# Performance work log

Hardware: AMD Instinct MI355X
Metric: run time of the kernel (lower is better)

## Reference

```python
import jax, jax.numpy as jnp
from jax import lax

D_MODEL = 1024
BATCH = 8
SEQ = 2048
DEPTH = 1
DEC_BATCH = 128
DEC_SEQ = 4
PAST_LEN = 16384

N_META = 16
D_MIX = D_MODEL
D_TM = D_MIX // 2
TM_HEAD = 64
TM_HEADS = D_TM // TM_HEAD
DECAY_RANK = 64
AAA_RANK = 64
GATE_RANK = 128
D_TM_PROJ = 3 * D_TM + DECAY_RANK + AAA_RANK + GATE_RANK
D_LRU = D_MIX - D_TM
LRU_BLOCKS = 8
LRU_BLOCK = D_LRU // LRU_BLOCKS
LRU_CONV_W = 4
LRU_C = 8.0
D_IN_PROJ = D_TM_PROJ + 2 * D_LRU
D_FF = 3 * D_MODEL
FFN_CONV_W = 3
EPS = 1e-6
GN_EPS = 64e-5


def _rms(x, g):
    xf = x.astype(jnp.float32)
    y = xf * lax.rsqrt(jnp.mean(xf * xf, -1, keepdims=True) + EPS)
    return (y * g.astype(jnp.float32)).astype(x.dtype)


def _causal_dwconv(x, buf, w, b):
    width = w.shape[0]
    seq = x.shape[1]
    xc = jnp.concatenate([buf.astype(x.dtype), x], axis=1)
    y = b + xc[:, 0:seq] * w[0]
    for j in range(1, width):
        y = y + xc[:, j:j + seq] * w[j]
    return y.astype(x.dtype), xc[:, seq:]


def _rwkv7(u, shift_buf, s0, mu, w0, w_up, a0, a_up, g_up, k_k, k_a, r_k, gn_g, gn_b):
    f32 = jnp.float32
    bsz, seq = u.shape[0], u.shape[1]
    prev = jnp.concatenate([shift_buf[:, None].astype(u.dtype), u[:, :-1]], axis=1)
    um = (u + (prev - u) * mu).astype(f32)
    cuts = [D_TM, 2 * D_TM, 3 * D_TM, 3 * D_TM + DECAY_RANK, 3 * D_TM + DECAY_RANK + AAA_RANK]
    r, k, v, xw, xa, xg = jnp.split(um, cuts, axis=-1)
    w_log = -jax.nn.softplus(-(w0 + jnp.tanh(xw) @ w_up)) - 0.5
    decay = jnp.exp(-jnp.exp(w_log))
    a = jax.nn.sigmoid(a0 + xa @ a_up)
    g = jax.nn.sigmoid(xg) @ g_up
    kk = k * k_k
    k = k * (1.0 + (a - 1.0) * k_a)
    heads = lambda t: t.astype(f32).reshape(bsz, seq, TM_HEADS, TM_HEAD)
    rh, kh, vh, dh, ah, kkh = map(heads, (r, k, v, decay, a, kk))
    kkh = kkh * lax.rsqrt(jnp.maximum(jnp.sum(kkh * kkh, -1, keepdims=True), 1e-24))

    def step(s, inp):
        r_t, d_t, k_t, v_t, kk_t, a_t = inp
        s_kk = jnp.einsum('bhvk,bhk->bhv', s, kk_t)
        s = (s * d_t[:, :, None, :]
             - s_kk[..., None] * (kk_t * a_t)[:, :, None, :]
             + v_t[..., None] * k_t[:, :, None, :])
        return s, jnp.einsum('bhvk,bhk->bhv', s, r_t)

    xs = tuple(jnp.moveaxis(t, 1, 0) for t in (rh, dh, kh, vh, kkh, ah))
    s_new, ys = lax.scan(step, s0.astype(f32), xs)
    y = jnp.moveaxis(ys, 0, 1)
    mean = jnp.mean(y, -1, keepdims=True)
    var = jnp.mean(jnp.square(y - mean), -1, keepdims=True)
    y = ((y - mean) * lax.rsqrt(var + GN_EPS)).reshape(bsz, seq, D_TM) * gn_g + gn_b
    bonus = (jnp.sum(rh * kh * r_k, -1, keepdims=True) * vh).reshape(bsz, seq, D_TM)
    out = (y + bonus) * g
    return out.astype(u.dtype), u[:, -1], s_new


def _rglru(xb, gate, conv_buf, h0, pos, conv_w, conv_b, wa, ba, wx, bx, lam, out_g):
    f32 = jnp.float32
    bsz, seq = xb.shape[0], xb.shape[1]
    xc, new_buf = _causal_dwconv(xb, conv_buf, conv_w, conv_b)
    xcf = xc.astype(f32)
    blocks = xcf.reshape(bsz, seq, LRU_BLOCKS, LRU_BLOCK)
    r_g = jax.nn.sigmoid(jnp.einsum('blhi,hij->blhj', blocks, wa).reshape(bsz, seq, D_LRU) + ba)
    i_g = jax.nn.sigmoid(jnp.einsum('blhi,hij->blhj', blocks, wx).reshape(bsz, seq, D_LRU) + bx)
    log_a = -LRU_C * r_g * jax.nn.softplus(-lam.astype(f32))
    a = jnp.exp(log_a)
    mult = jnp.where((pos == 0)[None, :, None], 1.0, jnp.sqrt(-jnp.expm1(2.0 * log_a)))
    b = xcf * i_g * mult
    b = b.at[:, 0].add(a[:, 0] * h0.astype(f32))

    def comb(l, r):
        return (l[0] * r[0], r[0] * l[1] + r[1])

    _, h = lax.associative_scan(comb, (a, b), axis=1)
    y = _rms(h * jax.nn.gelu(gate.astype(f32)), out_g)
    return y.astype(xb.dtype), new_buf, h[:, -1]


def _layer(x, pos, tm_shift, tm_wkv, lru_conv, lru_h, ffn_conv, w):
    (norm1_g, w_in, tm_mu, tm_w0, tm_w_up, tm_a0, tm_a_up, tm_g_up, tm_k_k, tm_k_a, tm_r_k,
     tm_gn_g, tm_gn_b, lru_conv_w, lru_conv_b, lru_wa, lru_ba, lru_wx, lru_bx, lru_lambda,
     lru_out_g, w_out, norm2_g, ffn_w_up, ffn_w_gate, ffn_conv_w, ffn_conv_b, ffn_w_down) = w
    xn = _rms(x, norm1_g)
    u = jnp.einsum('bld,de->ble', xn, w_in)
    u_tm, u_lx, u_lg = jnp.split(u, [D_TM_PROJ, D_TM_PROJ + D_LRU], axis=-1)
    y_tm, new_shift, new_wkv = _rwkv7(u_tm, tm_shift, tm_wkv, tm_mu, tm_w0, tm_w_up, tm_a0, tm_a_up,
                                      tm_g_up, tm_k_k, tm_k_a, tm_r_k, tm_gn_g, tm_gn_b)
    y_lru, new_lconv, new_h = _rglru(u_lx, u_lg, lru_conv, lru_h, pos, lru_conv_w, lru_conv_b,
                                     lru_wa, lru_ba, lru_wx, lru_bx, lru_lambda, lru_out_g)
    x = x + jnp.einsum('ble,ed->bld', jnp.concatenate([y_tm, y_lru], axis=-1), w_out)
    xn = _rms(x, norm2_g)
    up = jnp.einsum('bld,df->blf', xn, ffn_w_up)
    upc, new_fconv = _causal_dwconv(up, ffn_conv, ffn_conv_w, ffn_conv_b)
    hid = jax.nn.gelu(upc) * jnp.einsum('bld,df->blf', xn, ffn_w_gate)
    x = x + jnp.einsum('blf,fd->bld', hid, ffn_w_down)
    return x, (new_shift, new_wkv, new_lconv, new_h, new_fconv)


def setup_inputs(seed: int = 0) -> dict:
    key = jax.random.key(seed)
    ks = iter(jax.random.split(key, 48))
    nrm = lambda shape, scale: scale * jax.random.normal(next(ks), shape, jnp.float32)
    uni = lambda shape, lo, hi: jax.random.uniform(next(ks), shape, jnp.float32, lo, hi)
    a_init = uni((DEPTH, D_LRU), 0.9, 0.999) ** (1.0 / LRU_C)
    lam = jnp.log(a_init) - jnp.log1p(-a_init)
    return {
        'x_prompt': nrm((BATCH, SEQ, D_MODEL), 1.0),
        'x_sample': nrm((DEC_BATCH, DEC_SEQ, D_MODEL), 1.0),
        'state_tm_shift': nrm((DEPTH, DEC_BATCH, D_TM_PROJ), 1.0),
        'state_tm_wkv': nrm((DEPTH, DEC_BATCH, TM_HEADS, TM_HEAD, TM_HEAD), 0.1),
        'state_lru_conv': nrm((DEPTH, DEC_BATCH, LRU_CONV_W - 1, D_LRU), 1.0),
        'state_lru_h': nrm((DEPTH, DEC_BATCH, D_LRU), 0.5),
        'state_ffn_conv': nrm((DEPTH, DEC_BATCH, FFN_CONV_W - 1, D_FF), 1.0),
        'meta_tokens': nrm((N_META, D_MODEL), 1.0),
        'norm1_g': 1.0 + nrm((DEPTH, D_MODEL), 0.01),
        'w_in': nrm((DEPTH, D_MODEL, D_IN_PROJ), D_MODEL ** -0.5),
        'tm_mu': uni((DEPTH, D_TM_PROJ), 0.0, 1.0),
        'tm_w0': uni((DEPTH, D_TM), -6.0, 1.0),
        'tm_w_up': nrm((DEPTH, DECAY_RANK, D_TM), 0.1),
        'tm_a0': nrm((DEPTH, D_TM), 0.1),
        'tm_a_up': nrm((DEPTH, AAA_RANK, D_TM), 0.1),
        'tm_g_up': nrm((DEPTH, GATE_RANK, D_TM), GATE_RANK ** -0.5),
        'tm_k_k': 0.85 + nrm((DEPTH, D_TM), 0.02),
        'tm_k_a': 1.0 + nrm((DEPTH, D_TM), 0.02),
        'tm_r_k': nrm((DEPTH, TM_HEADS, TM_HEAD), 0.1),
        'tm_gn_g': 1.0 + nrm((DEPTH, D_TM), 0.01),
        'tm_gn_b': nrm((DEPTH, D_TM), 0.01),
        'lru_conv_w': nrm((DEPTH, LRU_CONV_W, D_LRU), LRU_CONV_W ** -0.5),
        'lru_conv_b': nrm((DEPTH, D_LRU), 0.01),
        'lru_wa': nrm((DEPTH, LRU_BLOCKS, LRU_BLOCK, LRU_BLOCK), LRU_BLOCK ** -0.5),
        'lru_ba': nrm((DEPTH, D_LRU), 0.1),
        'lru_wx': nrm((DEPTH, LRU_BLOCKS, LRU_BLOCK, LRU_BLOCK), LRU_BLOCK ** -0.5),
        'lru_bx': nrm((DEPTH, D_LRU), 0.1),
        'lru_lambda': lam,
        'lru_out_g': 1.0 + nrm((DEPTH, D_LRU), 0.01),
        'w_out': nrm((DEPTH, D_MIX, D_MODEL), D_MIX ** -0.5),
        'norm2_g': 1.0 + nrm((DEPTH, D_MODEL), 0.01),
        'ffn_w_up': nrm((DEPTH, D_MODEL, D_FF), D_MODEL ** -0.5),
        'ffn_w_gate': nrm((DEPTH, D_MODEL, D_FF), D_MODEL ** -0.5),
        'ffn_conv_w': nrm((DEPTH, FFN_CONV_W, D_FF), FFN_CONV_W ** -0.5),
        'ffn_conv_b': nrm((DEPTH, D_FF), 0.01),
        'ffn_w_down': nrm((DEPTH, D_FF, D_MODEL), D_FF ** -0.5),
        'norm_f_g': 1.0 + nrm((D_MODEL,), 0.01),
    }


def reference(x_prompt, x_sample, state_tm_shift, state_tm_wkv, state_lru_conv, state_lru_h,
              state_ffn_conv, meta_tokens, norm1_g, w_in, tm_mu, tm_w0, tm_w_up, tm_a0, tm_a_up,
              tm_g_up, tm_k_k, tm_k_a, tm_r_k, tm_gn_g, tm_gn_b, lru_conv_w, lru_conv_b, lru_wa,
              lru_ba, lru_wx, lru_bx, lru_lambda, lru_out_g, w_out, norm2_g, ffn_w_up, ffn_w_gate,
              ffn_conv_w, ffn_conv_b, ffn_w_down, norm_f_g):
    f32 = jnp.float32
    bsz = x_prompt.shape[0]
    xp = jnp.concatenate(
        [jnp.broadcast_to(meta_tokens[None].astype(x_prompt.dtype), (bsz, N_META, D_MODEL)), x_prompt],
        axis=1)
    xs = x_sample
    pos_p = jnp.arange(xp.shape[1])
    pos_s = PAST_LEN + jnp.arange(xs.shape[1])
    z_shift = jnp.zeros((bsz, D_TM_PROJ), xp.dtype)
    z_wkv = jnp.zeros((bsz, TM_HEADS, TM_HEAD, TM_HEAD), f32)
    z_lconv = jnp.zeros((bsz, LRU_CONV_W - 1, D_LRU), xp.dtype)
    z_h = jnp.zeros((bsz, D_LRU), f32)
    z_fconv = jnp.zeros((bsz, FFN_CONV_W - 1, D_FF), xp.dtype)
    p_states = [[] for _ in range(5)]
    s_states = [[] for _ in range(5)]
    for l in range(DEPTH):
        w = (norm1_g[l], w_in[l], tm_mu[l], tm_w0[l], tm_w_up[l], tm_a0[l], tm_a_up[l], tm_g_up[l],
             tm_k_k[l], tm_k_a[l], tm_r_k[l], tm_gn_g[l], tm_gn_b[l], lru_conv_w[l], lru_conv_b[l],
             lru_wa[l], lru_ba[l], lru_wx[l], lru_bx[l], lru_lambda[l], lru_out_g[l], w_out[l],
             norm2_g[l], ffn_w_up[l], ffn_w_gate[l], ffn_conv_w[l], ffn_conv_b[l], ffn_w_down[l])
        xp, ps = _layer(xp, pos_p, z_shift, z_wkv, z_lconv, z_h, z_fconv, w)
        xs, ss = _layer(xs, pos_s, state_tm_shift[l], state_tm_wkv[l], state_lru_conv[l],
                        state_lru_h[l], state_ffn_conv[l], w)
        for i in range(5):
            p_states[i].append(ps[i])
            s_states[i].append(ss[i])
    y_prompt = _rms(xp, norm_f_g)[:, N_META:]
    y_sample = _rms(xs, norm_f_g)
    p_tm_shift, p_tm_wkv, p_lru_conv, p_lru_h, p_ffn_conv = [jnp.stack(s) for s in p_states]
    s_tm_shift, s_tm_wkv, s_lru_conv, s_lru_h, s_ffn_conv = [jnp.stack(s) for s in s_states]
    return (y_prompt, y_sample, p_tm_shift, p_tm_wkv, p_lru_conv, p_lru_h, p_ffn_conv,
            s_tm_shift, s_tm_wkv, s_lru_conv, s_lru_h, s_ffn_conv)
```

## Files before the change

kernel.hip:

```cpp
#include <hip/hip_runtime.h>
#include <hip/hip_cooperative_groups.h>
#include <cstdio>
#include <cstdint>
#include <cmath>
namespace pg8 {
#define PG8_LAS __attribute__((address_space(3)))
typedef unsigned short bf16_t;
typedef short bf16x8 __attribute__((ext_vector_type(8)));
typedef float f32x4 __attribute__((ext_vector_type(4)));
typedef unsigned u32x4 __attribute__((ext_vector_type(4)));
constexpr int BM = 256, BK = 64, HALF = 128, HTB = HALF * BK * 2  , STAGE_BYTES = 8 * HTB, NXCD = 8, WGM = 8;

__host__ __device__ __forceinline__ int lds_byte(int r, int c) { const int st = (r >> 4) * 2 + (c >> 5), rr = r & 15, cc = c & 31, ob = rr * 64 + cc * 2; return st * 1024 + (ob ^ (((ob >> 9) & 1) << 5)); }
__host__ __device__ __forceinline__ void stage_rc(int b, int& R, int& C) { const int st = b / 1024, sb = b % 1024, swz = sb ^ (((sb >> 9) & 1) << 5); R = (st >> 1) * 16 + swz / 64; C = (st & 1) * 32 + (swz % 64) / 2; }
__host__ __device__ __forceinline__ int perm32(int rho) { const int n = rho >> 4, i = rho & 15; return 8 * (i >> 2) + 4 * n + (i & 3); }

struct Unit { int pm, pn; };
struct Gemm { const bf16_t* A; const bf16_t* Bt; int M, N, K; };

struct StaticOrder {
    int nM, nN, nwg, G, c;
    __host__ __device__ void init(int M, int N, int G_, int c_) { nM = M / BM; nN = N / BM; nwg = nM * nN; G = G_; c = c_; }
    __host__ __device__ bool next(int i, Unit& u) const {
        const long L = (long)i * G + c; if (L >= nwg) return false;
        int wgid = (int)L; { const int q = nwg / NXCD, r = nwg % NXCD, xcd = wgid % NXCD, off = wgid / NXCD; wgid = (xcd < r ? xcd * (q + 1) : r * (q + 1) + (xcd - r) * q) + off; }
        const int nig = WGM * nN, gid = wgid / nig, fm = gid * WGM, gsz = (nM - fm) < WGM ? (nM - fm) : WGM;
        u.pm = fm + ((wgid % nig) % gsz); u.pn = (wgid % nig) / gsz; return true;
    }
    __device__ __forceinline__ void a_ready(const Unit&) const {}
    __device__ __forceinline__ void done(const Unit&) const {}
};

__device__ __forceinline__ unsigned cvt_pk_bf16(float lo, float hi) { unsigned r; asm volatile("v_cvt_pk_bf16_f32 %0, %1, %2" : "=v"(r) : "v"(lo), "v"(hi)); return r; }
typedef float f32x2 __attribute__((ext_vector_type(2)));
template <class Epi, class Sched, bool ALIGN_EPI = false, bool SP2 = false>
__device__ __forceinline__ void gemm_phase(PG8_LAS unsigned char* lds, const Gemm g, const Sched& S, const Epi& E) {
    const int tid = threadIdx.x, wid = __builtin_amdgcn_readfirstlane(tid >> 6), lane = tid & 63, wr = wid >> 2, wc = wid & 3, fr = lane & 15, fq = lane >> 4;
    const int K = g.K, nt = K / BK;
    unsigned voffA[2], voffB[2];
#pragma unroll
    for (int i = 0; i < 2; ++i) { int R, C; stage_rc(tid * 16 + i * 8192, R, C); const int Rb = Epi::PERM ? ((R & ~31) + perm32(R & 31)) : R;
        voffA[i] = (unsigned)(R * K + C) * 2u; voffB[i] = (unsigned)(Rb * K + C) * 2u; }
    const size_t kstep = (size_t)(BK * 2);
    const size_t hstep = (size_t)HALF * K * 2;
    const size_t tstep = 2 * hstep;
    const unsigned ldsw = (unsigned)wid * 1024u;
    const int aoff = lds_byte(wr * 64 + fr, fq * 8), boff = lds_byte(wc * 32 + fr, fq * 8);
#define PG8_SA(b, h) (((b) * 2 + (h)) * HTB)
#define PG8_SB(b, h) ((4 + (b) * 2 + (h)) * HTB)
#define PG8_STAGE(bufoff, gbase, voff) do { _Pragma("unroll") for (int _i = 0; _i < 2; ++_i) \
        __builtin_amdgcn_global_load_lds((const unsigned*)((const char*)(gbase) + (voff)[_i]), (PG8_LAS unsigned*)(lds + (bufoff) + ldsw + _i * 8192), 16, 0, 0); } while (0)
#define PG8_LDA(dst, b, h) do { _Pragma("unroll") for (int m = 0; m < 4; ++m) _Pragma("unroll") for (int k = 0; k < 2; ++k) dst[m][k] = *(const PG8_LAS bf16x8*)(lds + PG8_SA(b, h) + aoff + m * 2048 + k * 1024); } while (0)
#define PG8_LDB(dst, b, h) do { _Pragma("unroll") for (int n = 0; n < 2; ++n) _Pragma("unroll") for (int k = 0; k < 2; ++k) dst[n][k] = *(const PG8_LAS bf16x8*)(lds + PG8_SB(b, h) + boff + n * 2048 + k * 1024); } while (0)
#define PG8_MMA(ai, bj, At, Bt) do { __builtin_amdgcn_s_setprio(1); _Pragma("unroll") for (int m = 0; m < 4; ++m) _Pragma("unroll") for (int n = 0; n < 2; ++n) _Pragma("unroll") for (int k = 0; k < 2; ++k) \
        acc[ai][bj][m][n] = __builtin_amdgcn_mfma_f32_16x16x32_bf16(Bt[n][k], At[m][k], acc[ai][bj][m][n], 0, 0, 0); __builtin_amdgcn_s_setprio(0); } while (0)
#define PG8_WAIT_V(n) asm volatile("s_waitcnt vmcnt(" #n ")" ::: "memory")
#define PG8_WAIT_L(n) asm volatile("s_waitcnt lgkmcnt(" #n ")" ::: "memory")
#define PG8_BAR __builtin_amdgcn_s_barrier()
#define PG8_SCHED __builtin_amdgcn_sched_barrier(0)
    Unit cur, nxt; int ui = 0;
    if (!S.next(0, cur)) return;
    f32x4 acc[2][2][4][2];
#pragma unroll
    for (int a = 0; a < 2; ++a)
#pragma unroll
        for (int b = 0; b < 2; ++b)
#pragma unroll
            for (int m = 0; m < 4; ++m)
#pragma unroll
                for (int n = 0; n < 2; ++n) acc[a][b][m][n] = (f32x4){0.f, 0.f, 0.f, 0.f};
    bf16x8 At[4][2], B0[2][2], B1[2][2];
    const char* cA = (const char*)g.A + (size_t)cur.pm * tstep; const char* cB = (const char*)g.Bt + (size_t)cur.pn * tstep;
    S.a_ready(cur);
    if constexpr (SP2) {
        PG8_STAGE(PG8_SB(0, 0), cB, voffB); PG8_STAGE(PG8_SB(0, 1), cB + hstep, voffB); PG8_STAGE(PG8_SA(0, 0), cA, voffA); PG8_STAGE(PG8_SA(0, 1), cA + hstep, voffA);
        if (wr == 1) PG8_BAR;
        PG8_WAIT_V(2); PG8_BAR;
        PG8_STAGE(PG8_SB(1, 0), cB + kstep, voffB); PG8_STAGE(PG8_SA(1, 0), cA + kstep, voffA); PG8_STAGE(PG8_SB(1, 1), cB + hstep + kstep, voffB);
        PG8_WAIT_V(6); PG8_BAR;
    } else {
        PG8_STAGE(PG8_SB(0, 0), cB, voffB); PG8_STAGE(PG8_SA(0, 0), cA, voffA); PG8_STAGE(PG8_SB(0, 1), cB + hstep, voffB); PG8_STAGE(PG8_SA(0, 1), cA + hstep, voffA);
        if (wr == 1) PG8_BAR;
        PG8_WAIT_V(4); PG8_BAR;
        PG8_STAGE(PG8_SB(1, 0), cB + kstep, voffB); PG8_STAGE(PG8_SA(1, 0), cA + kstep, voffA); PG8_STAGE(PG8_SB(1, 1), cB + hstep + kstep, voffB);
        PG8_WAIT_V(6); PG8_BAR;
    }
    for (;;) {
        const bool has_next = S.next(ui + 1, nxt);
        const char* nA = has_next ? (const char*)g.A + (size_t)nxt.pm * tstep : cA; const char* nB = has_next ? (const char*)g.Bt + (size_t)nxt.pn * tstep : cB;
        for (int t = 0; t < nt; t += 2) {
            const bool last = (t == nt - 2);
            const char* a1 = cA + (size_t)(t + 1) * kstep;
            const char* a2 = last ? nA : cA + (size_t)(t + 2) * kstep; const char* b2 = last ? nB : cB + (size_t)(t + 2) * kstep;
            const char* a3 = a2 + kstep; const char* b3 = b2 + kstep;
            if (last && has_next) S.a_ready(nxt);
            if constexpr (SP2) {
            PG8_LDB(B0, 0, 0); PG8_LDB(B1, 0, 1); PG8_SCHED; PG8_LDA(At, 0, 0); PG8_STAGE(PG8_SA(1, 1), a1 + hstep, voffA);
            PG8_WAIT_V(8); PG8_WAIT_L(0); PG8_BAR; PG8_MMA(0, 0, At, B0); PG8_MMA(0, 1, At, B1); PG8_BAR; PG8_SCHED;
            PG8_LDA(At, 0, 1); PG8_STAGE(PG8_SB(0, 0), b2, voffB); PG8_STAGE(PG8_SB(0, 1), b2 + hstep, voffB); PG8_STAGE(PG8_SA(0, 0), a2, voffA);
            PG8_WAIT_V(8); PG8_WAIT_L(0); PG8_BAR; PG8_MMA(1, 0, At, B0); PG8_MMA(1, 1, At, B1); PG8_BAR; PG8_SCHED;
            PG8_LDB(B0, 1, 0); PG8_LDB(B1, 1, 1); PG8_SCHED; PG8_LDA(At, 1, 0); PG8_STAGE(PG8_SA(0, 1), a2 + hstep, voffA);
            PG8_WAIT_V(8); PG8_WAIT_L(0); PG8_BAR; PG8_MMA(0, 0, At, B0); PG8_MMA(0, 1, At, B1); PG8_BAR; PG8_SCHED;
            PG8_LDA(At, 1, 1); PG8_STAGE(PG8_SB(1, 0), b3, voffB); PG8_STAGE(PG8_SB(1, 1), b3 + hstep, voffB); PG8_STAGE(PG8_SA(1, 0), a3, voffA);
            PG8_WAIT_V(8); PG8_WAIT_L(0); PG8_BAR; PG8_MMA(1, 0, At, B0); PG8_MMA(1, 1, At, B1); PG8_BAR; PG8_SCHED;
            } else {
            PG8_LDB(B0, 0, 0); PG8_SCHED; PG8_LDA(At, 0, 0); PG8_STAGE(PG8_SA(1, 1), a1 + hstep, voffA);
            PG8_WAIT_L(8); PG8_BAR; PG8_WAIT_L(0); PG8_MMA(0, 0, At, B0); PG8_BAR; PG8_SCHED;
            PG8_LDB(B1, 0, 1); PG8_STAGE(PG8_SB(0, 0), b2, voffB);
            PG8_BAR; PG8_WAIT_L(0); PG8_MMA(0, 1, At, B1); PG8_BAR;
            PG8_LDA(At, 0, 1); PG8_STAGE(PG8_SA(0, 0), a2, voffA);
            PG8_BAR; PG8_WAIT_L(0); PG8_MMA(1, 0, At, B0); PG8_BAR; PG8_SCHED;
            PG8_STAGE(PG8_SB(0, 1), b2 + hstep, voffB);
            PG8_WAIT_V(6); PG8_BAR; PG8_MMA(1, 1, At, B1); PG8_BAR;
            PG8_LDB(B0, 1, 0); PG8_SCHED; PG8_LDA(At, 1, 0); PG8_STAGE(PG8_SA(0, 1), a2 + hstep, voffA);
            PG8_WAIT_L(8); PG8_BAR; PG8_WAIT_L(0); PG8_MMA(0, 0, At, B0); PG8_BAR; PG8_SCHED;
            PG8_LDB(B1, 1, 1); PG8_STAGE(PG8_SB(1, 0), b3, voffB);
            PG8_BAR; PG8_WAIT_L(0); PG8_MMA(0, 1, At, B1); PG8_BAR;
            PG8_LDA(At, 1, 1); PG8_STAGE(PG8_SA(1, 0), a3, voffA);
            PG8_BAR; PG8_WAIT_L(0); PG8_MMA(1, 0, At, B0); PG8_BAR; PG8_SCHED;
            PG8_STAGE(PG8_SB(1, 1), b3 + hstep, voffB);
            PG8_WAIT_V(6); PG8_BAR; PG8_MMA(1, 1, At, B1); PG8_BAR;
            }
// ... 181 lines not shown
#pragma unroll
                for (int bj = 0; bj < 2; ++bj) {
                    const int col = EPI_COL(bj);
                    float g[8], u0[8], p1[8], p2[8];
                    { const f32x4 v0 = acc[ai][bj][m][0] * rs, v1 = acc[ai][bj][m][1] * rs; g[0] = v0.x; g[1] = v0.y; g[2] = v0.z; g[3] = v0.w; g[4] = v1.x; g[5] = v1.y; g[6] = v1.z; g[7] = v1.w; }
                    unpack8(*(const u32x4*)(up + (size_t)row * DFF + col), u0);
                    if (r1 >= 0) unpack8(*(const u32x4*)(up + (size_t)r1 * DFF + col), p1);
                    else if (ri.kind == 1) { const float* s = stf + ((size_t)ri.b * 2 + (1 + ri.t)) * DFF + col; const f32x4 a = *(const f32x4*)s, b = *(const f32x4*)(s + 4);
                        p1[0] = a.x; p1[1] = a.y; p1[2] = a.z; p1[3] = a.w; p1[4] = b.x; p1[5] = b.y; p1[6] = b.z; p1[7] = b.w; }
                    else {
#pragma unroll
                        for (int i = 0; i < 8; ++i) p1[i] = 0.f; }
                    if (r2 >= 0) unpack8(*(const u32x4*)(up + (size_t)r2 * DFF + col), p2);
                    else if (ri.kind == 1) { const float* s = stf + ((size_t)ri.b * 2 + ri.t) * DFF + col; const f32x4 a = *(const f32x4*)s, b = *(const f32x4*)(s + 4);
                        p2[0] = a.x; p2[1] = a.y; p2[2] = a.z; p2[3] = a.w; p2[4] = b.x; p2[5] = b.y; p2[6] = b.z; p2[7] = b.w; }
                    else {
#pragma unroll
                        for (int i = 0; i < 8; ++i) p2[i] = 0.f; }
                    float o[8];
#pragma unroll
                    for (int h = 0; h < 2; ++h) {
                        const f32x4 w0 = *(const f32x4*)(cw + col + 4 * h), w1 = *(const f32x4*)(cw + DFF + col + 4 * h), w2 = *(const f32x4*)(cw + 2 * DFF + col + 4 * h), bb = *(const f32x4*)(cb + col + 4 * h);
#pragma unroll
                        for (int i = 0; i < 4; ++i) { const int e = 4 * h + i; const float c = bb[i] + w0[i] * p2[e] + w1[i] * p1[e] + w2[i] * u0[e]; o[e] = gelu_tanh(c) * g[e]; }
                    }
                    u32x4 w; w.x = pk2(o[0], o[1]); w.y = pk2(o[2], o[3]); w.z = pk2(o[4], o[5]); w.w = pk2(o[6], o[7]);
                    *(u32x4*)(hid + (size_t)row * DFF + col) = w;
                }
            }
    }
};
struct EpiDown {
    static constexpr bool PERM = true, AFTER_DRAIN = false;
    float* x; float* ssq;
    __device__ __forceinline__ void operator()(const f32x4 (&acc)[2][2][4][2], const pg8::Unit& u, int wr, int wc, int fr, int fq) const {
#pragma unroll
        for (int ai = 0; ai < 2; ++ai)
#pragma unroll
            for (int m = 0; m < 4; ++m) {
                const int row = EPI_ROW(ai, m);
                float s = 0.f;
#pragma unroll
                for (int bj = 0; bj < 2; ++bj) {
                    const int col = EPI_COL(bj);
                    float* p = x + (size_t)row * D + col;
                    const f32x4 v0 = acc[ai][bj][m][0] + *(const f32x4*)p, v1 = acc[ai][bj][m][1] + *(const f32x4*)(p + 4);
                    *(f32x4*)p = v0; *(f32x4*)(p + 4) = v1;
                    s += (v0.x * v0.x + v0.y * v0.y) + (v0.z * v0.z + v0.w * v0.w) + (v1.x * v1.x + v1.y * v1.y) + (v1.z * v1.z + v1.w * v1.w);
                }
                s += __shfl_xor(s, 16); s += __shfl_xor(s, 32);
                if (fq == 0) ssq[(size_t)row * 16 + u.pn * 4 + wc] = s;
            }
    }
};
struct EpiPlain {
    static constexpr bool PERM = true, AFTER_DRAIN = false;
    bf16* O; int ldc;
    __device__ __forceinline__ void operator()(const f32x4 (&acc)[2][2][4][2], const pg8::Unit& u, int wr, int wc, int fr, int fq) const {
#pragma unroll
        for (int ai = 0; ai < 2; ++ai)
#pragma unroll
            for (int m = 0; m < 4; ++m) {
                const int row = EPI_ROW(ai, m);
#pragma unroll
                for (int bj = 0; bj < 2; ++bj) {
                    const int col = EPI_COL(bj);
                    const f32x4 v0 = acc[ai][bj][m][0], v1 = acc[ai][bj][m][1];
                    u32x4 w; w.x = pk2(v0.x, v0.y); w.y = pk2(v0.z, v0.w); w.z = pk2(v1.x, v1.y); w.w = pk2(v1.z, v1.w);
                    *(u32x4*)(O + (size_t)row * ldc + col) = w;
                }
            }
    }
};

#define XB_TMO      128
#define XB_XCNT(j)  (256  + 64 * (j))
#define XB_XSUB(j)  (1280 + 64 * (j))
#define XB_XGEN(j)  (2304 + 64 * (j))
#define XB_TOP      3328
#define XB_TOPGEN   3392
#define XCD_BAR_WORDS 3456
#define XB_SPIN_CAP (1u << 22)
__device__ __forceinline__ unsigned xb_ld(unsigned* p)              { return __hip_atomic_load(p, __ATOMIC_RELAXED, __HIP_MEMORY_SCOPE_AGENT); }
__device__ __forceinline__ unsigned xb_add(unsigned* p, unsigned v) { return __hip_atomic_fetch_add(p, v, __ATOMIC_RELAXED, __HIP_MEMORY_SCOPE_AGENT); }
__device__ __forceinline__ unsigned xb_xcc_id() { return (unsigned)__builtin_amdgcn_s_getreg((3 << 11) | 20) & 0xFu; }
#define XB_SPIN(cond, bar) do { unsigned _sp = 0; while (cond) { __builtin_amdgcn_s_sleep(1); \
// ... 18 lines not shown
    nloc = mine > 0u ? mine : 1u; nx = cnt > 0u ? cnt : 1u;
}
__device__ __forceinline__ void xcd_barrier(const XcdBarrier& b) {
    asm volatile("s_waitcnt vmcnt(0)" ::: "memory");
    __syncthreads();
    if (threadIdx.x == 0) {
        unsigned* bar = b.bar;
        __builtin_amdgcn_s_waitcnt(0);
        unsigned nloc = b.st[0], nx = b.st[1];
        if (nloc == 0u) { xcd_barrier_complete(bar, b.x, nloc, nx); b.st[0] = nloc; b.st[1] = nx; }
        const unsigned old = xb_add(&bar[XB_XSUB(b.x)], 1u);
        const unsigned gen = old / nloc;
        if (old + 1u == (gen + 1u) * nloc) {
            __builtin_amdgcn_fence(__ATOMIC_RELEASE, "agent");
            asm volatile("s_waitcnt vmcnt(0)" ::: "memory");
            const unsigned og = xb_add(&bar[XB_TOP], 1u);
            const unsigned tg = og / nx;
            if (og + 1u == (tg + 1u) * nx) xb_add(&bar[XB_TOPGEN], 1u);
            else XB_SPIN(xb_ld(&bar[XB_TOPGEN]) == tg, bar);
            __builtin_amdgcn_fence(__ATOMIC_ACQUIRE, "agent");
            xb_add(&bar[XB_XGEN(b.x)], 1u);
            asm volatile("s_waitcnt vmcnt(0)" ::: "memory");
        } else {
            XB_SPIN(xb_ld(&bar[XB_XGEN(b.x)]) == gen, bar);
            __builtin_amdgcn_fence(__ATOMIC_ACQUIRE, "agent");
            asm volatile("s_waitcnt vmcnt(0)" ::: "memory");
        }
    }
    __syncthreads();
}

__device__ __forceinline__ void p0_transpose_item(const float* W, int K, int N, bf16* WT, const float* ksc, LAS float* scr, int item, int lane) {
    const int nblk = N / 32, kb = item / nblk, nb = item % nblk, k0 = 64 * kb, n0 = 32 * nb;
#pragma unroll 8
    for (int i = 0; i < 32; ++i) { const int kk = 2 * i + (lane >> 5); float v = W[(size_t)(k0 + kk) * N + n0 + (lane & 31)]; if (ksc) v *= ksc[k0 + kk]; scr[kk * 33 + (lane & 31)] = v; }
    asm volatile("s_waitcnt lgkmcnt(0)" ::: "memory");
    const int c = lane & 7;
#pragma unroll
    for (int j = 0; j < 4; ++j) { const int n = (lane >> 3) + 8 * j; const LAS float* s = scr + (8 * c) * 33 + n;
        u32x4 o; o.x = pk2(s[0 * 33], s[1 * 33]); o.y = pk2(s[2 * 33], s[3 * 33]); o.z = pk2(s[4 * 33], s[5 * 33]); o.w = pk2(s[6 * 33], s[7 * 33]);
        *(u32x4*)(WT + (size_t)(n0 + n) * K + k0 + 8 * c) = o; }
    asm volatile("s_waitcnt lgkmcnt(0)" ::: "memory");
}
__device__ __forceinline__ void phase_p0(const Args& A, LAS unsigned char* lds, int G) {
    const int tid = threadIdx.x, lane = tid & 63, wave = tid >> 6;
    LAS float* scr = (LAS float*)(lds + wave * 16384);
    const int gw = blockIdx.x * 8 + wave, NGW = G * 8;
    unsigned char* ws = A.ws;
    constexpr int I_IN = 16 * 88, I_OUT = 16 * 32, I_UPI = 16 * 96, I_DN = 48 * 32, NIT = I_IN + I_OUT + 2 * I_UPI + I_DN;
    for (int it = gw; it < NIT; it += NGW) {
        int r = it;
        if (r < I_IN) { p0_transpose_item(A.in[I_WIN], D, DIN, (bf16*)(ws + WS_WIN), nullptr, scr, r, lane); continue; } r -= I_IN;
        if (r < I_OUT) { p0_transpose_item(A.in[I_WOUT], D, D, (bf16*)((unsigned char*)A.out + DO_WOUT), nullptr, scr, r, lane); continue; } r -= I_OUT;
        if (r < I_UPI) { p0_transpose_item(A.in[I_FUP], D, DFF, (bf16*)(ws + WS_WUP), A.in[I_N2G], scr, r, lane); continue; } r -= I_UPI;
        if (r < I_UPI) { p0_transpose_item(A.in[I_FGATE], D, DFF, (bf16*)(ws + WS_WGATE), A.in[I_N2G], scr, r, lane); continue; } r -= I_UPI;
        p0_transpose_item(A.in[I_FDOWN], DFF, D, (bf16*)(ws + WS_WDOWN), nullptr, scr, r, lane);
    }
    const int gt = blockIdx.x * 512 + tid, NGT = G * 512;
    { bf16* BA = (bf16*)(ws + WS_BA); const float* wup = A.in[I_WUP]; const float* aup = A.in[I_AUP]; const float* gup = A.in[I_GUP];
      for (int e = gt; e < 1536 * 256; e += NGT) { const int n = e >> 8, k = e & 255; float v = 0.f;
          if (n < 512) { if (k < 64) v = wup[k * 512 + n]; }
          else if (n < 1024) { if (k >= 64 && k < 128) v = aup[(k - 64) * 512 + n - 512]; }
          else { if (k >= 128) v = gup[(k - 128) * 512 + n - 1024]; }
          BA[e] = (bf16)f2bf(v); } }
    { bf16* BB = (bf16*)(ws + WS_BB); const float* wa = A.in[I_LWA]; const float* wx = A.in[I_LWX];
      for (int e = gt; e < 1024 * 512; e += NGT) { const int n = e >> 9, k = e & 511, nn = n & 511, h = nn >> 6, j = nn & 63; float v = 0.f;
          if ((k >> 6) == h) { const float* Wm = n < 512 ? wa : wx; v = Wm[(h * 64 + (k & 63)) * 64 + j]; }
// ... 189 lines not shown
    float d = dot4(S, o.kk);
    d += dpp_f<0xB1>(d); yp += dpp_f<0xB1>(yp); d += dpp_f<0x4E>(d); yp += dpp_f<0x4E>(yp);
    d += dpp_f<0x141>(d); yp += dpp_f<0x141>(yp); d += dpp_f<0x140>(d); yp += dpp_f<0x140>(yp);
    S = S * o.dd + d * o.nka + o.v * o.kp;
}
__device__ __forceinline__ float scan_step(f32x4& S, const StepOps& o) {
    float d = dot4(S, o.kk); d = allsum16(d);
    S = S * o.dd + d * o.nka + o.v * o.kp;
    float y = dot4(S, o.r); return allsum16(y);
}
__device__ __forceinline__ void phase_m2(const Args& A, LAS unsigned char* lds, int G) {
    const int tid = threadIdx.x, lane = tid & 63, wave = tid >> 6;
    unsigned char* ws = A.ws;
    const bf16* U = (const bf16*)(ws + WS_U); const bf16* REC = (const bf16*)(ws + WS_REC); float* Y = (float*)(ws + WS_Y);
    const float* LTOT = (const float*)((unsigned char*)A.out + DO_LTOT); float* CARRY = (float*)((unsigned char*)A.out + DO_CARRY);
    const float* mu = A.in[I_MU];
    for (int b = blockIdx.x; b < NB; b += G) {
        const int c = tid; float carry = LTOT[((size_t)512 * 2 + 1) * 512 + c];
        float Pv[64], Hv[64];
#pragma unroll
        for (int i = 0; i < 64; ++i) { const int un = b * 64 + i; Pv[i] = LTOT[((size_t)un * 2 + 0) * 512 + c]; Hv[i] = LTOT[((size_t)un * 2 + 1) * 512 + c]; }
#pragma unroll
        for (int i = 0; i < 64; ++i) { CARRY[((size_t)b * 64 + i) * 512 + c] = carry; carry = Pv[i] * carry + Hv[i]; }
        A.out[O_PLH + (size_t)b * 512 + c] = carry;
    }
    const int ks = lane & 15, rl = lane >> 4;
    for (int item = blockIdx.x; item < 256; item += G) {
        const int bh = item >> 2, q = item & 3, b = bh >> 3, h = bh & 7;
        const int k = tid & 63, sub = (tid >> 6) & 3;
        const float mu_r = mu[h * 64 + k], mu_v = mu[1024 + h * 64 + k];
        const int wv = wave & 3, vrow = 16 * q + 4 * wv + rl;
        f32x4 S = (f32x4){0.f, 0.f, 0.f, 0.f};
        Raw raw[8];
        LAS float* buf0 = (LAS float*)lds; LAS float* buf1 = (LAS float*)(lds + 49152); LAS float* ybuf = (LAS float*)(lds + 98304) + wv * 132;
        __syncthreads();
        if (wave >= 4) { m2_load(raw, REC, U, b, h, 0, 16, k, sub); m2_store(raw, buf0, mu_r, mu_v, k, sub, 16); m2_load(raw, REC, U, b, h, 16, 32, k, sub); }
        __syncthreads();
        for (int blk = 0; blk < 65; ++blk) {
            const int t0 = blk == 0 ? 0 : 16 + 32 * (blk - 1), ns = blk == 0 ? 16 : 32;
            if (wave >= 4) {
                if (blk + 1 < 65) m2_store(raw, (blk & 1) ? buf0 : buf1, mu_r, mu_v, k, sub, 32);
                if (blk + 2 < 65) m2_load(raw, REC, U, b, h, 16 + 32 * (blk + 1), 32, k, sub);
            } else {
                const LAS float* buf = (blk & 1) ? buf1 : buf0;
                StepOps oa, ob; ops_load(oa, buf, ks, vrow);
                float yp = 0.f;
                for (int s = 0; s < ns; s += 2) {
                    ops_load(ob, buf + (s + 1) * 384, ks, vrow);
                    scan_step2(S, oa, yp); ybuf[s * 4 + rl] = yp; yp = dot4(S, oa.r);
                    if (s + 2 < ns) ops_load(oa, buf + (s + 2) * 384, ks, vrow);
                    scan_step2(S, ob, yp); ybuf[(s + 1) * 4 + rl] = yp; yp = dot4(S, ob.r);
                }
                yp = allsum16(yp); ybuf[ns * 4 + rl] = yp;
                if (ks < ns) Y[(size_t)prompt_row(b, t0 + ks) * 512 + h * 64 + vrow] = ybuf[(ks + 1) * 4 + rl];
                if (ks + 16 < ns) Y[(size_t)prompt_row(b, t0 + ks + 16) * 512 + h * 64 + vrow] = ybuf[(ks + 17) * 4 + rl];
            }
            __syncthreads();
        }
        if (wave < 4) *(f32x4*)(A.out + O_PWKV + ((size_t)(b * 8 + h) * 64 + vrow) * 64 + 4 * ks) = S;
    }
    const float* swkv = A.in[I_SWKV]; const float* sts = A.in[I_STS];
#pragma unroll 2
    for (int task = blockIdx.x * 8 + wave; task < DB * NH * 16; task += G * 8) {
        const int bh = task >> 4, rg = task & 15, b = bh >> 3, h = bh & 7, v = 4 * rg + rl;
        f32x4 S = *(const f32x4*)(swkv + ((size_t)bh * 64 + v) * 64 + 4 * ks);
        const f32x4 mr4 = *(const f32x4*)(mu + h * 64 + 4 * ks); const float mv = mu[1024 + h * 64 + v];
        StepOps o[DS];
#pragma unroll
        for (int t = 0; t < DS; ++t) {
            const int row = R_SAMPLE + 4 * b + t;
            const bf16* rec = REC + ((size_t)row * 8 + h) * 256 + 4 * ks;
            const u32x2 wa = *(const u32x2*)rec, wx = *(const u32x2*)(rec + 64), wk = *(const u32x2*)(rec + 128), wp = *(const u32x2*)(rec + 192);
            const f32x4 a4 = (f32x4){lo16(wa.x), hi16(wa.x), lo16(wa.y), hi16(wa.y)};
            o[t].dd = 1.f - (f32x4){lo16(wx.x), hi16(wx.x), lo16(wx.y), hi16(wx.y)};
            o[t].kk = (f32x4){lo16(wk.x), hi16(wk.x), lo16(wk.y), hi16(wk.y)}; o[t].kp = (f32x4){lo16(wp.x), hi16(wp.x), lo16(wp.y), hi16(wp.y)};
            const u32x2 wr_ = *(const u32x2*)(U + (size_t)row * DIN + h * 64 + 4 * ks);
            const f32x4 ur4 = (f32x4){lo16(wr_.x), hi16(wr_.x), lo16(wr_.y), hi16(wr_.y)};
            const float uv = bf2f(U[(size_t)row * DIN + 1024 + h * 64 + v]);
            f32x4 pr4; float pv;
            if (t > 0) { const u32x2 w = *(const u32x2*)(U + (size_t)(row - 1) * DIN + h * 64 + 4 * ks); pr4 = (f32x4){lo16(w.x), hi16(w.x), lo16(w.y), hi16(w.y)}; pv = bf2f(U[(size_t)(row - 1) * DIN + 1024 + h * 64 + v]); }
            else { pr4 = *(const f32x4*)(sts + (size_t)b * DTMP + h * 64 + 4 * ks); pv = sts[(size_t)b * DTMP + 1024 + h * 64 + v]; }
            o[t].r = ur4 + (pr4 - ur4) * mr4; o[t].v = uv + (pv - uv) * mv; o[t].nka = -(o[t].kk * a4);
        }
// ... 30 lines not shown
        else if (ri.kind == 1) ld8f(sts + (size_t)ri.b * DTMP + 1024 + c, pv);
        else {
#pragma unroll
            for (int i = 0; i < 8; ++i) pv[i] = 0.f; }
        if (ri.kind == 0) ld8f(CARRY + ((size_t)ri.b * 64 + ((row & 2047) >> 5)) * 512 + c, cr);
        else {
#pragma unroll
            for (int i = 0; i < 8; ++i) cr[i] = 0.f; }
        float s = 0.f;
#pragma unroll
        for (int i = 0; i < 8; ++i) s += y[i];
        const float mean = sum8(s) * (1.f / 64.f);
        float q = 0.f;
#pragma unroll
        for (int i = 0; i < 8; ++i) { y[i] -= mean; q += y[i] * y[i]; }
        const float rstd = rsqrtf(sum8(q) * (1.f / 64.f) + GN_EPS);
        float o[8];
#pragma unroll
        for (int i = 0; i < 8; ++i) { const float vv = uv[i] + (pv[i] - uv[i]) * mv[i]; o[i] = (y[i] * rstd * gg[i] + gb[i] + bon * vv) * g[i]; }
        *(u32x4*)(mo + c) = pack8(o);
        float z[8], s2 = 0.f;
#pragma unroll
        for (int i = 0; i < 8; ++i) { z[i] = (hv[i] + pp[i] * cr[i]) * gelu_tanh(gt[i]); s2 += z[i] * z[i]; }
        const float rs = rsqrtf(wave_sum(s2) * (1.f / 512.f) + EPS);
#pragma unroll
        for (int i = 0; i < 8; ++i) o[i] = z[i] * rs * og[i];
        *(u32x4*)(mo + 512 + c) = pack8(o);
    }
}

__device__ __forceinline__ void phase_final(const Args& A, int G) {
    const int tid = threadIdx.x, lane = tid & 63, wave = tid >> 6;
    const int gw = blockIdx.x * 8 + wave, NGW = G * 8;
    const float* ssq = (const float*)(A.ws + WS_SSQ2); const float* gf = A.in[I_NFG];
    for (int row = gw; row < M_MAIN; row += NGW) {
        const float rs = row_rs(ssq, row);
        f32x4* p = (f32x4*)(A.out + (size_t)row * D);
#pragma unroll
        for (int j = 0; j < 4; ++j) { const f32x4 g = ((const f32x4*)gf)[lane + 64 * j]; f32x4 v = p[lane + 64 * j]; v = v * rs * g; p[lane + 64 * j] = v; }
    }
}

namespace cg = cooperative_groups;
__global__ void __launch_bounds__(512, 2) mk_fwd(Args args) {
    extern __shared__ __attribute__((aligned(16))) unsigned char lds_raw[];
    LAS unsigned char* lds = (LAS unsigned char*)lds_raw;
    const int G = gridDim.x, tid = threadIdx.x;
    volatile LAS unsigned* MISC = (volatile LAS unsigned*)(lds + 131072 + 320);
    if (tid < 64) ((LAS unsigned*)(lds + 131072))[tid + 64] = 0u, ((LAS unsigned*)(lds + 131072))[tid] = 0u;
    __syncthreads();
    const int lo = args.ph_lo, hi = args.ph_hi;
    XcdBarrier bar; bar.bar = (unsigned*)(args.ws + WS_CTL) + 4096; bar.x = 0; bar.st = nullptr;
    if (hi - lo > 1) bar = xcd_barrier_post((unsigned*)(args.ws + WS_CTL) + 4096, MISC + 8);
    if (lo < 0) cg::this_grid().sync();
#define IN(k) (lo <= (k) && (k) < hi)
#define SEAM(k) do { if (IN(k) && IN((k) + 1)) xcd_barrier(bar); } while (0)
    unsigned char* ws = args.ws; unsigned char* ob = (unsigned char*)args.out;
    if (IN(0)) { phase_p0(args, lds, G); } SEAM(0);
    if (IN(1)) { pg8::Gemm g{(const bf16*)(ws + WS_XN), (const bf16*)(ws + WS_WIN), MP, DIN, D}; pg8::StaticOrder S; S.init(MP, DIN, G, (int)blockIdx.x);
        EpiPlain E{(bf16*)(ws + WS_U), DIN}; pg8::gemm_phase<EpiPlain, pg8::StaticOrder, true, true>(lds, g, S, E); } SEAM(1);
    if (IN(2)) { phase_e1(args, G); } SEAM(2);
    if (IN(3)) {
        { pg8::Gemm g{(const bf16*)(ws + WS_AP), (const bf16*)(ws + WS_BA), MP, 1536, 256}; pg8::StaticOrder S; S.init(MP, 1536, G, (int)blockIdx.x);
          EpiPlain E{(bf16*)(ob + DO_GA), 1536}; pg8::gemm_phase<EpiPlain, pg8::StaticOrder, true, true>(lds, g, S, E); }
        { pg8::Gemm g{(const bf16*)(ws + WS_XC), (const bf16*)(ws + WS_BB), MP, 1024, 512}; pg8::StaticOrder S; S.init(MP, 1024, G, (int)blockIdx.x);
          EpiPlain E{(bf16*)(ws + WS_GB), 1024}; pg8::gemm_phase<EpiPlain, pg8::StaticOrder, true, true>(lds, g, S, E); }
    } SEAM(3);
    if (IN(4)) { phase_e2(args, G); } SEAM(4);
    if (IN(5)) { phase_m2(args, lds, G); } SEAM(5);
    if (IN(6)) { phase_m3(args, G); } SEAM(6);
    if (IN(7)) { pg8::Gemm g{(const bf16*)(ws + WS_MIX), (const bf16*)(ob + DO_WOUT), MP, D, D}; pg8::StaticOrder S; S.init(MP, D, G, (int)blockIdx.x);
        EpiX1 E{args.in[I_XP], args.in[I_XS], args.in[I_META], args.out, (bf16*)(ws + WS_X1B), (float*)(ws + WS_SSQ1)};
        pg8::gemm_phase<EpiX1, pg8::StaticOrder, true, true>(lds, g, S, E); } SEAM(7);
    if (IN(8)) { pg8::Gemm g{(const bf16*)(ws + WS_X1B), (const bf16*)(ws + WS_WUP), MP, DFF, D}; pg8::StaticOrder S; S.init(MP, DFF, G, (int)blockIdx.x);
        EpiUp E{(const float*)(ws + WS_SSQ1), (bf16*)(ws + WS_UP), args.out + O_PFC, args.out + O_SFC};
        pg8::gemm_phase<EpiUp, pg8::StaticOrder, true, true>(lds, g, S, E); } SEAM(8);
    if (IN(9)) { pg8::Gemm g{(const bf16*)(ws + WS_X1B), (const bf16*)(ws + WS_WGATE), M_MAIN, DFF, D}; pg8::StaticOrder S; S.init(M_MAIN, DFF, G, (int)blockIdx.x);
        EpiGate E{(const float*)(ws + WS_SSQ1), (const bf16*)(ws + WS_UP), args.in[I_SFC], args.in[I_FCW], args.in[I_FCB], (bf16*)(ws + WS_HID)};
        pg8::gemm_phase<EpiGate, pg8::StaticOrder, true, true>(lds, g, S, E); } SEAM(9);
    if (IN(10)) { pg8::Gemm g{(const bf16*)(ws + WS_HID), (const bf16*)(ws + WS_WDOWN), M_MAIN, D, DFF}; pg8::StaticOrder S; S.init(M_MAIN, D, G, (int)blockIdx.x);
        EpiDown E{args.out, (float*)(ws + WS_SSQ2)};
        pg8::gemm_phase<EpiDown, pg8::StaticOrder, true, true>(lds, g, S, E); } SEAM(10);
    if (IN(11)) { phase_final(args, G); }
#undef IN
#undef SEAM
}

extern "C" void kernel_launch(void* const* d_in, const int* in_sizes, int n_in, void* d_out, int out_size, void* d_ws, size_t ws_size, hipStream_t stream) {
    static int grid = 0;
    if (grid == 0) {
        if (n_in != N_IN || (size_t)out_size != O_END || ws_size < 256 * MiB) { fprintf(stderr, "kernel_launch: unexpected shapes n_in %d out %d ws %zu\n", n_in, out_size, ws_size); grid = -1; return; }
        int dev = 0, cus = 0, per_cu = 0;
        (void)hipGetDevice(&dev); (void)hipDeviceGetAttribute(&cus, hipDeviceAttributeMultiprocessorCount, dev);
        if (hipFuncSetAttribute((const void*)mk_fwd, hipFuncAttributeMaxDynamicSharedMemorySize, LDS_BYTES) != hipSuccess) { fprintf(stderr, "kernel_launch: hipFuncSetAttribute failed\n"); grid = -1; return; }
        if (hipOccupancyMaxActiveBlocksPerMultiprocessor(&per_cu, (const void*)mk_fwd, 512, LDS_BYTES) != hipSuccess || per_cu < 1) per_cu = 1;
        (void)hipGetLastError();
        grid = cus > 0 ? cus : 256;
    }
    if (grid < 0) return;
    Args a{};
    for (int i = 0; i < N_IN; ++i) a.in[i] = (const float*)d_in[i];
    a.out = (float*)d_out; a.ws = (unsigned char*)d_ws;
#if MK_ONE_LAUNCH
    (void)hipMemsetAsync((char*)d_ws + WS_CTL, 0, CTL_ZERO_BYTES, stream);
    a.ph_lo = 0; a.ph_hi = NPH;
    void* kargs[] = {&a};
    hipError_t e = hipLaunchCooperativeKernel((const void*)mk_fwd, dim3(grid), dim3(512), kargs, LDS_BYTES, stream);
    if (e != hipSuccess) fprintf(stderr, "cooperative launch failed: %s (grid %d)\n", hipGetErrorString(e), grid);
#else
    for (int ph = 0; ph < NPH; ++ph) for (int rep = 0; rep < 1 + ((MK_REP_MASK >> ph) & 1); ++rep) { a.ph_lo = ph; a.ph_hi = ph + 1; hipLaunchKernelGGL(mk_fwd, dim3(grid), dim3(512), LDS_BYTES, stream, a); }
#endif
}
```

Before: 1.352 ms.

## Split-K the sample-row down projection with atomic adds to balance tiles

```diff
diff --git a/kernel.hip b/kernel.hip
--- a/kernel.hip
+++ b/kernel.hip
@@ -15,17 +15,17 @@
 __host__ __device__ __forceinline__ void stage_rc(int b, int& R, int& C) { const int st = b / 1024, sb = b % 1024, swz = sb ^ (((sb >> 9) & 1) << 5); R = (st >> 1) * 16 + swz / 64; C = (st & 1) * 32 + (swz % 64) / 2; }
 __host__ __device__ __forceinline__ int perm32(int rho) { const int n = rho >> 4, i = rho & 15; return 8 * (i >> 2) + 4 * n + (i & 3); }
 
-struct Unit { int pm, pn; };
+struct Unit { int pm, pn, ko, nt; };
 struct Gemm { const bf16_t* A; const bf16_t* Bt; int M, N, K; };
 
 struct StaticOrder {
-    int nM, nN, nwg, G, c;
-    __host__ __device__ void init(int M, int N, int G_, int c_) { nM = M / BM; nN = N / BM; nwg = nM * nN; G = G_; c = c_; }
+    int nM, nN, nwg, G, c, ntk;
+    __host__ __device__ void init(int M, int N, int G_, int c_, int K_) { nM = M / BM; nN = N / BM; nwg = nM * nN; G = G_; c = c_; ntk = K_ / BK; }
     __host__ __device__ bool next(int i, Unit& u) const {
         const long L = (long)i * G + c; if (L >= nwg) return false;
         int wgid = (int)L; { const int q = nwg / NXCD, r = nwg % NXCD, xcd = wgid % NXCD, off = wgid / NXCD; wgid = (xcd < r ? xcd * (q + 1) : r * (q + 1) + (xcd - r) * q) + off; }
         const int nig = WGM * nN, gid = wgid / nig, fm = gid * WGM, gsz = (nM - fm) < WGM ? (nM - fm) : WGM;
-        u.pm = fm + ((wgid % nig) % gsz); u.pn = (wgid % nig) / gsz; return true;
+        u.pm = fm + ((wgid % nig) % gsz); u.pn = (wgid % nig) / gsz; u.ko = 0; u.nt = ntk; return true;
     }
     __device__ __forceinline__ void a_ready(const Unit&) const {}
     __device__ __forceinline__ void done(const Unit&) const {}
@@ -36,7 +36,7 @@
 template <class Epi, class Sched, bool ALIGN_EPI = false, bool SP2 = false>
 __device__ __forceinline__ void gemm_phase(PG8_LAS unsigned char* lds, const Gemm g, const Sched& S, const Epi& E) {
     const int tid = threadIdx.x, wid = __builtin_amdgcn_readfirstlane(tid >> 6), lane = tid & 63, wr = wid >> 2, wc = wid & 3, fr = lane & 15, fq = lane >> 4;
-    const int K = g.K, nt = K / BK;
+    const int K = g.K;
     unsigned voffA[2], voffB[2];
 #pragma unroll
     for (int i = 0; i < 2; ++i) { int R, C; stage_rc(tid * 16 + i * 8192, R, C); const int Rb = Epi::PERM ? ((R & ~31) + perm32(R & 31)) : R;
@@ -70,7 +70,7 @@
 #pragma unroll
                 for (int n = 0; n < 2; ++n) acc[a][b][m][n] = (f32x4){0.f, 0.f, 0.f, 0.f};
     bf16x8 At[4][2], B0[2][2], B1[2][2];
-    const char* cA = (const char*)g.A + (size_t)cur.pm * tstep; const char* cB = (const char*)g.Bt + (size_t)cur.pn * tstep;
+    const char* cA = (const char*)g.A + (size_t)cur.pm * tstep + (size_t)cur.ko * 2; const char* cB = (const char*)g.Bt + (size_t)cur.pn * tstep + (size_t)cur.ko * 2;
     S.a_ready(cur);
     if constexpr (SP2) {
         PG8_STAGE(PG8_SB(0, 0), cB, voffB); PG8_STAGE(PG8_SB(0, 1), cB + hstep, voffB); PG8_STAGE(PG8_SA(0, 0), cA, voffA); PG8_STAGE(PG8_SA(0, 1), cA + hstep, voffA);
@@ -87,7 +87,8 @@
     }
     for (;;) {
         const bool has_next = S.next(ui + 1, nxt);
-        const char* nA = has_next ? (const char*)g.A + (size_t)nxt.pm * tstep : cA; const char* nB = has_next ? (const char*)g.Bt + (size_t)nxt.pn * tstep : cB;
+        const char* nA = has_next ? (const char*)g.A + (size_t)nxt.pm * tstep + (size_t)nxt.ko * 2 : cA; const char* nB = has_next ? (const char*)g.Bt + (size_t)nxt.pn * tstep + (size_t)nxt.ko * 2 : cB;
+        const int nt = cur.nt;
         for (int t = 0; t < nt; t += 2) {
             const bool last = (t == nt - 2);
             const char* a1 = cA + (size_t)(t + 1) * kstep;
@@ -335,26 +336,40 @@
 };
 struct EpiDown {
     static constexpr bool PERM = true, AFTER_DRAIN = false;
-    float* x; float* ssq;
+    float* x;
     __device__ __forceinline__ void operator()(const f32x4 (&acc)[2][2][4][2], const pg8::Unit& u, int wr, int wc, int fr, int fq) const {
+        const bool part = u.nt != DFF / 64;
 #pragma unroll
         for (int ai = 0; ai < 2; ++ai)
 #pragma unroll
             for (int m = 0; m < 4; ++m) {
                 const int row = EPI_ROW(ai, m);
-                float s = 0.f;
 #pragma unroll
                 for (int bj = 0; bj < 2; ++bj) {
                     const int col = EPI_COL(bj);
                     float* p = x + (size_t)row * D + col;
-                    const f32x4 v0 = acc[ai][bj][m][0] + *(const f32x4*)p, v1 = acc[ai][bj][m][1] + *(const f32x4*)(p + 4);
-                    *(f32x4*)p = v0; *(f32x4*)(p + 4) = v1;
-                    s += (v0.x * v0.x + v0.y * v0.y) + (v0.z * v0.z + v0.w * v0.w) + (v1.x * v1.x + v1.y * v1.y) + (v1.z * v1.z + v1.w * v1.w);
+                    if (part) {
+#pragma unroll
+                        for (int i = 0; i < 4; ++i) { unsafeAtomicAdd(p + i, acc[ai][bj][m][0][i]); unsafeAtomicAdd(p + 4 + i, acc[ai][bj][m][1][i]); }
+                    } else {
+                        const f32x4 v0 = acc[ai][bj][m][0] + *(const f32x4*)p, v1 = acc[ai][bj][m][1] + *(const f32x4*)(p + 4);
+                        *(f32x4*)p = v0; *(f32x4*)(p + 4) = v1;
+                    }
                 }
-                s += __shfl_xor(s, 16); s += __shfl_xor(s, 32);
-                if (fq == 0) ssq[(size_t)row * 16 + u.pn * 4 + wc] = s;
             }
     }
+};
+struct DownOrder {
+    pg8::StaticOrder base; int G, c;
+    __device__ void init(int G_, int c_) { base.init(R_SAMPLE, D, G_, c_, DFF); G = G_; c = c_; }
+    __device__ bool next(int i, pg8::Unit& u) const {
+        const int nb = (256 - c + G - 1) / G;
+        if (i < nb) return base.next(i, u);
+        const int j = (i - nb) * G + c; if (j >= 48) return false;
+        u.pm = 64 + j / 24; u.pn = (j / 6) % 4; u.ko = (j % 6) * 512; u.nt = 8; return true;
+    }
+    __device__ __forceinline__ void a_ready(const pg8::Unit&) const {}
+    __device__ __forceinline__ void done(const pg8::Unit&) const {}
 };
 struct EpiPlain {
     static constexpr bool PERM = true, AFTER_DRAIN = false;
@@ -439,7 +454,7 @@
 
 __device__ __forceinline__ void p0_transpose_item(const float* W, int K, int N, bf16* WT, const float* ksc, LAS float* scr, int item, int lane) {
     const int nblk = N / 32, kb = item / nblk, nb = item % nblk, k0 = 64 * kb, n0 = 32 * nb;
-#pragma unroll 8
+#pragma unroll
     for (int i = 0; i < 32; ++i) { const int kk = 2 * i + (lane >> 5); float v = W[(size_t)(k0 + kk) * N + n0 + (lane & 31)]; if (ksc) v *= ksc[k0 + kk]; scr[kk * 33 + (lane & 31)] = v; }
     asm volatile("s_waitcnt lgkmcnt(0)" ::: "memory");
     const int c = lane & 7;
@@ -695,7 +710,7 @@
         const int wv = wave & 3, vrow = 16 * q + 4 * wv + rl;
         f32x4 S = (f32x4){0.f, 0.f, 0.f, 0.f};
         Raw raw[8];
-        LAS float* buf0 = (LAS float*)lds; LAS float* buf1 = (LAS float*)(lds + 49152); LAS float* ybuf = (LAS float*)(lds + 98304) + wv * 132;
+        LAS float* buf0 = (LAS float*)lds; LAS float* buf1 = (LAS float*)(lds + 50688); LAS float* ybuf = (LAS float*)(lds + 101376) + wv * 132;
         __syncthreads();
         if (wave >= 4) { m2_load(raw, REC, U, b, h, 0, 16, k, sub); m2_store(raw, buf0, mu_r, mu_v, k, sub, 16); m2_load(raw, REC, U, b, h, 16, 32, k, sub); }
         __syncthreads();
@@ -711,7 +726,7 @@
                 for (int s = 0; s < ns; s += 2) {
                     ops_load(ob, buf + (s + 1) * 384, ks, vrow);
                     scan_step2(S, oa, yp); ybuf[s * 4 + rl] = yp; yp = dot4(S, oa.r);
-                    if (s + 2 < ns) ops_load(oa, buf + (s + 2) * 384, ks, vrow);
+                    ops_load(oa, buf + (s + 2) * 384, ks, vrow);
                     scan_step2(S, ob, yp); ybuf[(s + 1) * 4 + rl] = yp; yp = dot4(S, ob.r);
                 }
                 yp = allsum16(yp); ybuf[ns * 4 + rl] = yp;
@@ -808,12 +823,18 @@
 __device__ __forceinline__ void phase_final(const Args& A, int G) {
     const int tid = threadIdx.x, lane = tid & 63, wave = tid >> 6;
     const int gw = blockIdx.x * 8 + wave, NGW = G * 8;
-    const float* ssq = (const float*)(A.ws + WS_SSQ2); const float* gf = A.in[I_NFG];
+    const float* gf = A.in[I_NFG];
+    f32x4 g[4];
+#pragma unroll
+    for (int j = 0; j < 4; ++j) g[j] = ((const f32x4*)gf)[lane + 64 * j];
     for (int row = gw; row < M_MAIN; row += NGW) {
-        const float rs = row_rs(ssq, row);
         f32x4* p = (f32x4*)(A.out + (size_t)row * D);
-#pragma unroll
-        for (int j = 0; j < 4; ++j) { const f32x4 g = ((const f32x4*)gf)[lane + 64 * j]; f32x4 v = p[lane + 64 * j]; v = v * rs * g; p[lane + 64 * j] = v; }
+        f32x4 v[4]; float s = 0.f;
+#pragma unroll
+        for (int j = 0; j < 4; ++j) { v[j] = p[lane + 64 * j]; s += (v[j].x * v[j].x + v[j].y * v[j].y) + (v[j].z * v[j].z + v[j].w * v[j].w); }
+        const float rs = rsqrtf(wave_sum(s) * (1.f / D) + EPS);
+#pragma unroll
+        for (int j = 0; j < 4; ++j) p[lane + 64 * j] = v[j] * rs * g[j];
     }
 }
 
@@ -833,30 +854,30 @@
 #define SEAM(k) do { if (IN(k) && IN((k) + 1)) xcd_barrier(bar); } while (0)
     unsigned char* ws = args.ws; unsigned char* ob = (unsigned char*)args.out;
     if (IN(0)) { phase_p0(args, lds, G); } SEAM(0);
-    if (IN(1)) { pg8::Gemm g{(const bf16*)(ws + WS_XN), (const bf16*)(ws + WS_WIN), MP, DIN, D}; pg8::StaticOrder S; S.init(MP, DIN, G, (int)blockIdx.x);
+    if (IN(1)) { pg8::Gemm g{(const bf16*)(ws + WS_XN), (const bf16*)(ws + WS_WIN), MP, DIN, D}; pg8::StaticOrder S; S.init(MP, DIN, G, (int)blockIdx.x, D);
         EpiPlain E{(bf16*)(ws + WS_U), DIN}; pg8::gemm_phase<EpiPlain, pg8::StaticOrder, true, true>(lds, g, S, E); } SEAM(1);
     if (IN(2)) { phase_e1(args, G); } SEAM(2);
     if (IN(3)) {
-        { pg8::Gemm g{(const bf16*)(ws + WS_AP), (const bf16*)(ws + WS_BA), MP, 1536, 256}; pg8::StaticOrder S; S.init(MP, 1536, G, (int)blockIdx.x);
+        { pg8::Gemm g{(const bf16*)(ws + WS_AP), (const bf16*)(ws + WS_BA), MP, 1536, 256}; pg8::StaticOrder S; S.init(MP, 1536, G, (int)blockIdx.x, 256);
           EpiPlain E{(bf16*)(ob + DO_GA), 1536}; pg8::gemm_phase<EpiPlain, pg8::StaticOrder, true, true>(lds, g, S, E); }
-        { pg8::Gemm g{(const bf16*)(ws + WS_XC), (const bf16*)(ws + WS_BB), MP, 1024, 512}; pg8::StaticOrder S; S.init(MP, 1024, G, (int)blockIdx.x);
+        { pg8::Gemm g{(const bf16*)(ws + WS_XC), (const bf16*)(ws + WS_BB), MP, 1024, 512}; pg8::StaticOrder S; S.init(MP, 1024, G, (int)blockIdx.x, 512);
           EpiPlain E{(bf16*)(ws + WS_GB), 1024}; pg8::gemm_phase<EpiPlain, pg8::StaticOrder, true, true>(lds, g, S, E); }
     } SEAM(3);
     if (IN(4)) { phase_e2(args, G); } SEAM(4);
     if (IN(5)) { phase_m2(args, lds, G); } SEAM(5);
     if (IN(6)) { phase_m3(args, G); } SEAM(6);
-    if (IN(7)) { pg8::Gemm g{(const bf16*)(ws + WS_MIX), (const bf16*)(ob + DO_WOUT), MP, D, D}; pg8::StaticOrder S; S.init(MP, D, G, (int)blockIdx.x);
+    if (IN(7)) { pg8::Gemm g{(const bf16*)(ws + WS_MIX), (const bf16*)(ob + DO_WOUT), MP, D, D}; pg8::StaticOrder S; S.init(MP, D, G, (int)blockIdx.x, D);
         EpiX1 E{args.in[I_XP], args.in[I_XS], args.in[I_META], args.out, (bf16*)(ws + WS_X1B), (float*)(ws + WS_SSQ1)};
         pg8::gemm_phase<EpiX1, pg8::StaticOrder, true, true>(lds, g, S, E); } SEAM(7);
-    if (IN(8)) { pg8::Gemm g{(const bf16*)(ws + WS_X1B), (const bf16*)(ws + WS_WUP), MP, DFF, D}; pg8::StaticOrder S; S.init(MP, DFF, G, (int)blockIdx.x);
+    if (IN(8)) { pg8::Gemm g{(const bf16*)(ws + WS_X1B), (const bf16*)(ws + WS_WUP), MP, DFF, D}; pg8::StaticOrder S; S.init(MP, DFF, G, (int)blockIdx.x, D);
         EpiUp E{(const float*)(ws + WS_SSQ1), (bf16*)(ws + WS_UP), args.out + O_PFC, args.out + O_SFC};
         pg8::gemm_phase<EpiUp, pg8::StaticOrder, true, true>(lds, g, S, E); } SEAM(8);
-    if (IN(9)) { pg8::Gemm g{(const bf16*)(ws + WS_X1B), (const bf16*)(ws + WS_WGATE), M_MAIN, DFF, D}; pg8::StaticOrder S; S.init(M_MAIN, DFF, G, (int)blockIdx.x);
+    if (IN(9)) { pg8::Gemm g{(const bf16*)(ws + WS_X1B), (const bf16*)(ws + WS_WGATE), M_MAIN, DFF, D}; pg8::StaticOrder S; S.init(M_MAIN, DFF, G, (int)blockIdx.x, D);
         EpiGate E{(const float*)(ws + WS_SSQ1), (const bf16*)(ws + WS_UP), args.in[I_SFC], args.in[I_FCW], args.in[I_FCB], (bf16*)(ws + WS_HID)};
         pg8::gemm_phase<EpiGate, pg8::StaticOrder, true, true>(lds, g, S, E); } SEAM(9);
-    if (IN(10)) { pg8::Gemm g{(const bf16*)(ws + WS_HID), (const bf16*)(ws + WS_WDOWN), M_MAIN, D, DFF}; pg8::StaticOrder S; S.init(M_MAIN, D, G, (int)blockIdx.x);
-        EpiDown E{args.out, (float*)(ws + WS_SSQ2)};
-        pg8::gemm_phase<EpiDown, pg8::StaticOrder, true, true>(lds, g, S, E); } SEAM(10);
+    if (IN(10)) { pg8::Gemm g{(const bf16*)(ws + WS_HID), (const bf16*)(ws + WS_WDOWN), M_MAIN, D, DFF}; DownOrder S; S.init(G, (int)blockIdx.x);
+        EpiDown E{args.out};
+        pg8::gemm_phase<EpiDown, DownOrder, true, true>(lds, g, S, E); } SEAM(10);
     if (IN(11)) { phase_final(args, G); }
 #undef IN
 #undef SEAM
```

New measurement: 1.317 ms. 2.6% less time.
